# Performance work log

Measured on AMD Instinct MI355X. Metric: run time of the kernel, lower is better.

Reference implementation:

```python
"""One inference step (1 layer) of a hybrid decoder: parallel short gated convolution + mLSTM
matrix memory branches merged by per-channel sigmoid gates, then a squared-ReLU MLP, with
DeepNorm post-LayerNorm residuals. One set of weights serves two request groups.

Inputs:
  x_prompt    (BATCH, SEQ, D_MODEL)        new sequences, positions 0..SEQ-1
  x_sample    (DEC_BATCH, DEC_SEQ, D_MODEL) new tokens at positions PAST_LEN..PAST_LEN+DEC_SEQ-1
  state_conv  (DEPTH, DEC_BATCH, CONV_W-1, D_CONV)    last 2 rows of the conv input C*(W_h x)
  state_C     (DEPTH, DEC_BATCH, N_HEADS, D_HEAD, D_HEAD) stabilised mLSTM matrix memory (k x v)
  state_n     (DEPTH, DEC_BATCH, N_HEADS, D_HEAD)     stabilised mLSTM normaliser vector
  state_m     (DEPTH, DEC_BATCH, N_HEADS)             mLSTM running-max stabiliser
  weights with leading DEPTH axis (see setup_inputs).
Output tuple:
  (y_prompt (BATCH,SEQ,D_MODEL), y_sample (DEC_BATCH,DEC_SEQ,D_MODEL),
   conv_prompt (DEPTH,BATCH,CONV_W-1,D_CONV), conv_sample (DEPTH,DEC_BATCH,CONV_W-1,D_CONV),
   C_prompt (DEPTH,BATCH,N_HEADS,D_HEAD,D_HEAD), C_sample (DEPTH,DEC_BATCH,N_HEADS,D_HEAD,D_HEAD),
   n_prompt (DEPTH,BATCH,N_HEADS,D_HEAD), n_sample (DEPTH,DEC_BATCH,N_HEADS,D_HEAD),
   m_prompt (DEPTH,BATCH,N_HEADS), m_sample (DEPTH,DEC_BATCH,N_HEADS))
"""
import jax, jax.numpy as jnp
from jax import lax

D_MODEL = 1024
BATCH = 8
SEQ = 2048
DEPTH = 1
DEC_BATCH = 128
DEC_SEQ = 4

D_CONV = D_MODEL
CONV_W = 3
N_HEADS = 4
D_HEAD = D_MODEL // N_HEADS
D_MLSTM = N_HEADS * D_HEAD
D_FF = 4 * D_MODEL
CHUNK = 128
LN_EPS = 1e-5
ALPHA = (2.0 * DEPTH) ** 0.25
BETA = (8.0 * DEPTH) ** -0.25
F_BIAS_LO = 3.0
F_BIAS_HI = 6.0
D_IN = 3 * D_CONV + 4 * D_MLSTM + 2 * N_HEADS + 2 * D_MODEL


def _split_points():
    sizes = (D_CONV, D_CONV, D_CONV, D_MLSTM, D_MLSTM, D_MLSTM, D_MLSTM,
             N_HEADS, N_HEADS, D_MODEL, D_MODEL)
    pts, acc = [], 0
    for s in sizes[:-1]:
        acc += s
        pts.append(acc)
    return pts


def layer_norm(x, g, b):
    xf = x.astype(jnp.float32)
    mu = jnp.mean(xf, axis=-1, keepdims=True)
    xc = xf - mu
    var = jnp.mean(xc * xc, axis=-1, keepdims=True)
    y = xc * lax.rsqrt(var + LN_EPS) * g.astype(jnp.float32) + b.astype(jnp.float32)
    return y.astype(x.dtype)


def short_conv(u, buf, w):
    """Causal depthwise conv of width CONV_W. u (B,T,Dc), buf (B,CONV_W-1,Dc), w (CONV_W,Dc)."""
    T = u.shape[1]
    up = jnp.concatenate([buf.astype(u.dtype), u], axis=1)
    y = up[:, 0:T] * w[0]
    for j in range(1, CONV_W):
        y = y + up[:, j:j + T] * w[j]
    return y, up[:, -(CONV_W - 1):]


def mlstm_chunkwise(q, k, v, logi, logf, C0, n0, m0, chunk):
    """Exact per-token mLSTM in chunkwise-parallel form with running-max stabiliser.
    q,k,v (B,T,H,D) f32; logi, logf (B,T,H) f32; C0 (B,H,D,D); n0 (B,H,D); m0 (B,H).
    Returns h (B,T,H,D) and final (C, n, m) in stabilised form."""
    Bsz, T, H, D = q.shape
    nc = T // chunk
    L = chunk

    def to_chunks(a):
        return a.reshape(Bsz, nc, L, H, D).transpose(1, 0, 3, 2, 4)

    def g_chunks(a):
        return a.reshape(Bsz, nc, L, H).transpose(1, 0, 3, 2)

    mask = jnp.tril(jnp.ones((L, L), dtype=bool))

    def step(carry, xs):
        C, n, m = carry
        qc, kc, vc, ic, fc = xs
        b = jnp.cumsum(fc, axis=-1)
        inter = b + m[..., None]
        Dm = b[..., :, None] - b[..., None, :] + ic[..., None, :]
        Dm = jnp.where(mask, Dm, -jnp.inf)
        m_t = jnp.maximum(inter, jnp.max(Dm, axis=-1))
        w_inter = jnp.exp(inter - m_t)
        S = jnp.einsum('bhtd,bhsd->bhts', qc, kc) * jnp.exp(Dm - m_t[..., None])
        num = (w_inter[..., None] * jnp.einsum('bhtd,bhdv->bhtv', qc, C)
               + jnp.einsum('bhts,bhsv->bhtv', S, vc))
        den = w_inter * jnp.einsum('bhtd,bhd->bht', qc, n) + jnp.sum(S, axis=-1)
        h = num / jnp.maximum(jnp.abs(den), jnp.exp(-m_t))[..., None]
        m_new = m_t[..., -1]
        decay = jnp.exp(b[..., -1] + m - m_new)
        ws = jnp.exp(ic + b[..., -1:] - b - m_new[..., None])
        C_new = decay[..., None, None] * C + jnp.einsum('bhs,bhsd,bhsv->bhdv', ws, kc, vc)
        n_new = decay[..., None] * n + jnp.einsum('bhs,bhsd->bhd', ws, kc)
        return (C_new, n_new, m_new), h

    (C, n, m), hs = lax.scan(step, (C0, n0, m0),
                             (to_chunks(q), to_chunks(k), to_chunks(v), g_chunks(logi), g_chunks(logf)))
    h = hs.transpose(1, 0, 3, 2, 4).reshape(Bsz, T, H, D)
    return h, C, n, m


def hybrid_layer(x, conv_buf, C0, n0, m0, chunk, w_in, b_gate, conv_w, w_conv_out, mh_g,
                 w_m_out, w_o, ln1_g, ln1_b, w_ff1, w_ff2, ln2_g, ln2_b):
    Bsz, T, _ = x.shape
    f32 = jnp.float32
    z = x @ w_in
    (bg, cg, hc, q, k, v, o, ig, fg, gc, gm) = jnp.split(z, _split_points(), axis=-1)
    conv, new_buf = short_conv(cg * hc, conv_buf, conv_w)
    y_conv = (bg * conv) @ w_conv_out
    qf = q.reshape(Bsz, T, N_HEADS, D_HEAD).astype(f32)
    kf = k.reshape(Bsz, T, N_HEADS, D_HEAD).astype(f32) * (D_HEAD ** -0.5)
    vf = v.reshape(Bsz, T, N_HEADS, D_HEAD).astype(f32)
    bgf = b_gate.astype(f32)
    logi = ig.astype(f32) + bgf[:N_HEADS]
    logf = jax.nn.log_sigmoid(fg.astype(f32) + bgf[N_HEADS:])
    h, C, n, m = mlstm_chunkwise(qf, kf, vf, logi, logf, C0.astype(f32), n0.astype(f32),
                                 m0.astype(f32), chunk)
    mu = jnp.mean(h, axis=-1, keepdims=True)
    hc_ = h - mu
    h = hc_ * lax.rsqrt(jnp.mean(hc_ * hc_, axis=-1, keepdims=True) + LN_EPS)
    h = h.reshape(Bsz, T, D_MLSTM) * mh_g.astype(f32) * jax.nn.sigmoid(o.astype(f32))
    y_m = h.astype(x.dtype) @ w_m_out
    merged = jax.nn.sigmoid(gc) * y_conv + jax.nn.sigmoid(gm) * y_m
    x1 = layer_norm(ALPHA * x + merged @ w_o, ln1_g, ln1_b)
    hid = jnp.square(jax.nn.relu(x1 @ w_ff1))
    x2 = layer_norm(ALPHA * x1 + hid @ w_ff2, ln2_g, ln2_b)
    dt = x.dtype
    return x2, new_buf.astype(dt), C.astype(dt), n.astype(dt), m.astype(dt)


def setup_inputs(seed: int = 0) -> dict:
    key = jax.random.key(seed)
    ks = jax.random.split(key, 24)
    nrm = lambda kk, shape, s: jax.random.normal(kk, shape, jnp.float32) * s
    f_bias = jnp.linspace(F_BIAS_LO, F_BIAS_HI, N_HEADS, dtype=jnp.float32)
    b_gate = jnp.concatenate([
        nrm(ks[9], (DEPTH, N_HEADS), 0.1),
        f_bias[None, :] + nrm(ks[10], (DEPTH, N_HEADS), 0.1)], axis=-1)
    return {
        "x_prompt": nrm(ks[0], (BATCH, SEQ, D_MODEL), 1.0),
        "x_sample": nrm(ks[1], (DEC_BATCH, DEC_SEQ, D_MODEL), 1.0),
        "state_conv": nrm(ks[2], (DEPTH, DEC_BATCH, CONV_W - 1, D_CONV), 1.0),
        "state_C": nrm(ks[3], (DEPTH, DEC_BATCH, N_HEADS, D_HEAD, D_HEAD), 0.1),
        "state_n": nrm(ks[4], (DEPTH, DEC_BATCH, N_HEADS, D_HEAD), 0.1),
        "state_m": 1.0 + nrm(ks[5], (DEPTH, DEC_BATCH, N_HEADS), 0.5),
        "w_in": nrm(ks[6], (DEPTH, D_MODEL, D_IN), D_MODEL ** -0.5),
        "b_gate": b_gate,
        "conv_w": nrm(ks[7], (DEPTH, CONV_W, D_CONV), CONV_W ** -0.5),
        "w_conv_out": nrm(ks[8], (DEPTH, D_CONV, D_MODEL), BETA * D_CONV ** -0.5),
        "mh_g": 1.0 + nrm(ks[11], (DEPTH, D_MLSTM), 0.02),
        "w_m_out": nrm(ks[12], (DEPTH, D_MLSTM, D_MODEL), BETA * D_MLSTM ** -0.5),
        "w_o": nrm(ks[13], (DEPTH, D_MODEL, D_MODEL), BETA * D_MODEL ** -0.5),
        "ln1_g": 1.0 + nrm(ks[14], (DEPTH, D_MODEL), 0.02),
        "ln1_b": nrm(ks[15], (DEPTH, D_MODEL), 0.02),
        "w_ff1": nrm(ks[16], (DEPTH, D_MODEL, D_FF), BETA * D_MODEL ** -0.5),
        "w_ff2": nrm(ks[17], (DEPTH, D_FF, D_MODEL), BETA * D_FF ** -0.5),
        "ln2_g": 1.0 + nrm(ks[18], (DEPTH, D_MODEL), 0.02),
        "ln2_b": nrm(ks[19], (DEPTH, D_MODEL), 0.02),
    }


def reference(x_prompt, x_sample, state_conv, state_C, state_n, state_m, w_in, b_gate, conv_w,
              w_conv_out, mh_g, w_m_out, w_o, ln1_g, ln1_b, w_ff1, w_ff2, ln2_g, ln2_b):
    dt = x_prompt.dtype
    chunk_p = CHUNK if SEQ % CHUNK == 0 else SEQ
    xp, xs = x_prompt, x_sample
    cp_l, cs_l, Cp_l, Cs_l, np_l, ns_l, mp_l, ms_l = [], [], [], [], [], [], [], []
    for l in range(DEPTH):
        params = (w_in[l], b_gate[l], conv_w[l], w_conv_out[l], mh_g[l], w_m_out[l], w_o[l],
                  ln1_g[l], ln1_b[l], w_ff1[l], w_ff2[l], ln2_g[l], ln2_b[l])
        xp, cp, Cp, np_, mp = hybrid_layer(
            xp, jnp.zeros((BATCH, CONV_W - 1, D_CONV), dt),
            jnp.zeros((BATCH, N_HEADS, D_HEAD, D_HEAD), jnp.float32),
            jnp.zeros((BATCH, N_HEADS, D_HEAD), jnp.float32),
            jnp.zeros((BATCH, N_HEADS), jnp.float32), chunk_p, *params)
        xs, cs, Cs, ns, ms = hybrid_layer(
            xs, state_conv[l], state_C[l], state_n[l], state_m[l], DEC_SEQ, *params)
        cp_l.append(cp); cs_l.append(cs); Cp_l.append(Cp); Cs_l.append(Cs)
        np_l.append(np_); ns_l.append(ns); mp_l.append(mp); ms_l.append(ms)
    return (xp, xs, jnp.stack(cp_l), jnp.stack(cs_l), jnp.stack(Cp_l), jnp.stack(Cs_l),
            jnp.stack(np_l), jnp.stack(ns_l), jnp.stack(mp_l), jnp.stack(ms_l))
```

## Files before the change

### kernel.hip

```cpp
#include <hip/hip_runtime.h>
#include <hip/hip_cooperative_groups.h>
#include <cstdio>
namespace cg = cooperative_groups;

#ifndef PHMASK
#define PHMASK 1023
#endif
#ifndef MK_MULTI
#define MK_MULTI 0
#endif

#define LAS __attribute__((address_space(3)))
typedef unsigned short bf16_t;
typedef short bf16x8 __attribute__((ext_vector_type(8)));
typedef float f32x4 __attribute__((ext_vector_type(4)));
typedef float f32x2 __attribute__((ext_vector_type(2)));
typedef unsigned u32x4 __attribute__((ext_vector_type(4)));
typedef unsigned u32x2 __attribute__((ext_vector_type(2)));

constexpr int DM = 1024, NPROMPT = 8 * 2048, NSAMPLE = 128 * 4, NTOK = NPROMPT + NSAMPLE;
constexpr int SEQ = 2048, NH = 4, DH = 256, DFF = 4096, DIN = 9224, NZ = 9216, ZC = 5120;
constexpr float ALPHA = 1.189207115002721f;
constexpr float LN_EPS = 1e-5f;
constexpr int Z_BG = 0, Z_U = 1024, Z_O = 2048, Z_GC = 3072, Z_GM = 4096;
// ... 74 lines not shown
    asm volatile("s_waitcnt vmcnt(0)" ::: "memory");
    __syncthreads();
    if (threadIdx.x == 0) {
        unsigned* bar = b.bar;
        __builtin_amdgcn_s_waitcnt(0);
        unsigned nloc = b.st[0], nx = b.st[1];
        if (nloc == 0u) { xcd_barrier_complete(bar, b.x, nloc, nx); b.st[0] = nloc; b.st[1] = nx; }
        const unsigned old = xb_add(&bar[XB_XSUB(b.x)], 1u);
        const unsigned gen = old / nloc;
        if (old + 1u == (gen + 1u) * nloc) {
            __builtin_amdgcn_fence(__ATOMIC_RELEASE, "agent");
            asm volatile("s_waitcnt vmcnt(0)" ::: "memory");
            const unsigned og = xb_add(&bar[XB_TOP], 1u);
            const unsigned tg = og / nx;
            if (og + 1u == (tg + 1u) * nx) xb_add(&bar[XB_TOPGEN], 1u);
            else XB_SPIN(xb_ld(&bar[XB_TOPGEN]) == tg, bar);
            __builtin_amdgcn_fence(__ATOMIC_ACQUIRE, "agent");
            xb_add(&bar[XB_XGEN(b.x)], 1u);
            asm volatile("s_waitcnt vmcnt(0)" ::: "memory");
        } else {
            XB_SPIN(xb_ld(&bar[XB_XGEN(b.x)]) == gen, bar);
            __builtin_amdgcn_fence(__ATOMIC_ACQUIRE, "agent");
            asm volatile("s_waitcnt vmcnt(0)" ::: "memory");
        }
    }
    __syncthreads();
}

namespace pg8 {
constexpr int BM = 256, BK = 64, HALF = 128, HTB = HALF * BK * 2, NXCD = 8, WGM = 8;
__host__ __device__ __forceinline__ int lds_byte(int r, int c) { const int st = (r >> 4) * 2 + (c >> 5), rr = r & 15, cc = c & 31, ob = rr * 64 + cc * 2; return st * 1024 + (ob ^ (((ob >> 9) & 1) << 5)); }
__host__ __device__ __forceinline__ void stage_rc(int b, int& R, int& C) { const int st = b / 1024, sb = b % 1024, swz = sb ^ (((sb >> 9) & 1) << 5); R = (st >> 1) * 16 + swz / 64; C = (st & 1) * 32 + (swz % 64) / 2; }
__host__ __device__ __forceinline__ int perm32(int rho) { const int n = rho >> 4, i = rho & 15; return 8 * (i >> 2) + 4 * n + (i & 3); }
struct Unit { int pm, pn; };
struct Gemm { const bf16_t* A; const bf16_t* Bt; int M, N, K; };
struct StaticOrder {
    int nM, nN, nwg, G, c;
    __device__ void init(int M, int N, int G_, int c_) { nM = M / BM; nN = N / BM; nwg = nM * nN; G = G_; c = c_; }
    __device__ bool next(int i, Unit& u) const {
        const long L = (long)i * G + c; if (L >= nwg) return false;
        int wgid = (int)L; { const int q = nwg / NXCD, r = nwg % NXCD, xcd = wgid % NXCD, off = wgid / NXCD; wgid = (xcd < r ? xcd * (q + 1) : r * (q + 1) + (xcd - r) * q) + off; }
        const int nig = WGM * nN, gid = wgid / nig, fm = gid * WGM, gsz = (nM - fm) < WGM ? (nM - fm) : WGM;
        u.pm = fm + ((wgid % nig) % gsz); u.pn = (wgid % nig) / gsz; return true;
    }
};

template <class Epi>
__device__ __forceinline__ void gemm_phase(LAS unsigned char* lds, const Gemm g, const StaticOrder& S, const Epi& E) {
    const int tid = threadIdx.x, wid = __builtin_amdgcn_readfirstlane(tid >> 6), lane = tid & 63, wr = wid >> 2, wc = wid & 3, fr = lane & 15, fq = lane >> 4;
    const int K = g.K, nt = K / BK;
    unsigned voffA[2], voffB[2];
#pragma unroll
    for (int i = 0; i < 2; ++i) { int R, C; stage_rc(tid * 16 + i * 8192, R, C); const int Rb = (R & ~31) + perm32(R & 31);
        voffA[i] = (unsigned)(R * K + C) * 2u; voffB[i] = (unsigned)(Rb * K + C) * 2u; }
    const size_t kstep = (size_t)(BK * 2);
    const size_t hstep = (size_t)HALF * K * 2;
    const size_t tstep = 2 * hstep;
    const unsigned ldsw = (unsigned)wid * 1024u;
    const int aoff = lds_byte(wr * 64 + fr, fq * 8), boff = lds_byte(wc * 32 + fr, fq * 8);
#define PG8_SA(b, h) (((b) * 2 + (h)) * HTB)
#define PG8_SB(b, h) ((4 + (b) * 2 + (h)) * HTB)
#define PG8_STAGE(bufoff, gbase, voff) do { _Pragma("unroll") for (int _i = 0; _i < 2; ++_i) \
        __builtin_amdgcn_global_load_lds((const unsigned*)((const char*)(gbase) + (voff)[_i]), (LAS unsigned*)(lds + (bufoff) + ldsw + _i * 8192), 16, 0, 0); } while (0)
#define PG8_LDA(dst, b, h) do { _Pragma("unroll") for (int m = 0; m < 4; ++m) _Pragma("unroll") for (int k = 0; k < 2; ++k) dst[m][k] = *(const LAS bf16x8*)(lds + PG8_SA(b, h) + aoff + m * 2048 + k * 1024); } while (0)
#define PG8_LDB(dst, b, h) do { _Pragma("unroll") for (int n = 0; n < 2; ++n) _Pragma("unroll") for (int k = 0; k < 2; ++k) dst[n][k] = *(const LAS bf16x8*)(lds + PG8_SB(b, h) + boff + n * 2048 + k * 1024); } while (0)
#define PG8_MMA(ai, bj, At, Bt) do { __builtin_amdgcn_s_setprio(1); _Pragma("unroll") for (int m = 0; m < 4; ++m) _Pragma("unroll") for (int n = 0; n < 2; ++n) _Pragma("unroll") for (int k = 0; k < 2; ++k) \
        acc[ai][bj][m][n] = __builtin_amdgcn_mfma_f32_16x16x32_bf16(Bt[n][k], At[m][k], acc[ai][bj][m][n], 0, 0, 0); __builtin_amdgcn_s_setprio(0); } while (0)
#define PG8_WAIT_V(n) asm volatile("s_waitcnt vmcnt(" #n ")" ::: "memory")
#define PG8_WAIT_L(n) asm volatile("s_waitcnt lgkmcnt(" #n ")" ::: "memory")
#define PG8_BAR __builtin_amdgcn_s_barrier()
#define PG8_SCHED __builtin_amdgcn_sched_barrier(0)
    Unit cur, nxt; int ui = 0;
    if (!S.next(0, cur)) return;
    f32x4 acc[2][2][4][2];
#pragma unroll
    for (int a = 0; a < 2; ++a)
#pragma unroll
        for (int b = 0; b < 2; ++b)
#pragma unroll
            for (int m = 0; m < 4; ++m)
#pragma unroll
                for (int n = 0; n < 2; ++n) acc[a][b][m][n] = (f32x4){0.f, 0.f, 0.f, 0.f};
    bf16x8 At[4][2], B0[2][2], B1[2][2];
    const char* cA = (const char*)g.A + (size_t)cur.pm * tstep; const char* cB = (const char*)g.Bt + (size_t)cur.pn * tstep;
    PG8_STAGE(PG8_SB(0, 0), cB, voffB); PG8_STAGE(PG8_SA(0, 0), cA, voffA); PG8_STAGE(PG8_SB(0, 1), cB + hstep, voffB); PG8_STAGE(PG8_SA(0, 1), cA + hstep, voffA);
    if (wr == 1) PG8_BAR;
    PG8_WAIT_V(4); PG8_BAR;
    PG8_STAGE(PG8_SB(1, 0), cB + kstep, voffB); PG8_STAGE(PG8_SA(1, 0), cA + kstep, voffA); PG8_STAGE(PG8_SB(1, 1), cB + hstep + kstep, voffB);
    PG8_WAIT_V(6); PG8_BAR;
    for (;;) {
        const bool has_next = S.next(ui + 1, nxt);
        const char* nA = has_next ? (const char*)g.A + (size_t)nxt.pm * tstep : cA; const char* nB = has_next ? (const char*)g.Bt + (size_t)nxt.pn * tstep : cB;
        for (int t = 0; t < nt; t += 2) {
            const bool last = (t == nt - 2);
            const char* a1 = cA + (size_t)(t + 1) * kstep;
            const char* a2 = last ? nA : cA + (size_t)(t + 2) * kstep; const char* b2 = last ? nB : cB + (size_t)(t + 2) * kstep;
            const char* a3 = a2 + kstep; const char* b3 = b2 + kstep;
            PG8_LDB(B0, 0, 0); PG8_SCHED; PG8_LDA(At, 0, 0); PG8_STAGE(PG8_SA(1, 1), a1 + hstep, voffA);
            PG8_WAIT_L(8); PG8_BAR; PG8_WAIT_L(0); PG8_MMA(0, 0, At, B0); PG8_BAR; PG8_SCHED;
            PG8_LDB(B1, 0, 1); PG8_STAGE(PG8_SB(0, 0), b2, voffB);
            PG8_BAR; PG8_WAIT_L(0); PG8_MMA(0, 1, At, B1); PG8_BAR;
            PG8_LDA(At, 0, 1); PG8_STAGE(PG8_SA(0, 0), a2, voffA);
            PG8_BAR; PG8_WAIT_L(0); PG8_MMA(1, 0, At, B0); PG8_BAR; PG8_SCHED;
            PG8_STAGE(PG8_SB(0, 1), b2 + hstep, voffB);
            PG8_WAIT_V(6); PG8_BAR; PG8_MMA(1, 1, At, B1); PG8_BAR;
            PG8_LDB(B0, 1, 0); PG8_SCHED; PG8_LDA(At, 1, 0); PG8_STAGE(PG8_SA(0, 1), a2 + hstep, voffA);
            PG8_WAIT_L(8); PG8_BAR; PG8_WAIT_L(0); PG8_MMA(0, 0, At, B0); PG8_BAR; PG8_SCHED;
            PG8_LDB(B1, 1, 1); PG8_STAGE(PG8_SB(1, 0), b3, voffB);
            PG8_BAR; PG8_WAIT_L(0); PG8_MMA(0, 1, At, B1); PG8_BAR;
            PG8_LDA(At, 1, 1); PG8_STAGE(PG8_SA(1, 0), a3, voffA);
            PG8_BAR; PG8_WAIT_L(0); PG8_MMA(1, 0, At, B0); PG8_BAR; PG8_SCHED;
            PG8_STAGE(PG8_SB(1, 1), b3 + hstep, voffB);
            PG8_WAIT_V(6); PG8_BAR; PG8_MMA(1, 1, At, B1); PG8_BAR;
        }
        E(acc, cur, wr, wc, fr, fq);
        if (!has_next) break;
#pragma unroll
        for (int a = 0; a < 2; ++a)
#pragma unroll
            for (int b = 0; b < 2; ++b)
#pragma unroll
                for (int m = 0; m < 4; ++m)
#pragma unroll
                    for (int n = 0; n < 2; ++n) acc[a][b][m][n] = (f32x4){0.f, 0.f, 0.f, 0.f};
        cur = nxt; cA = nA; cB = nB; ++ui;
// ... 48 lines not shown
                }
            EPI_LOOP_END
            return;
        }
        const int zc0 = pn < 4 ? pn * 256 : Z_O + (pn - 24) * 256;
        const bool sg = pn >= 24;
        EPI_LOOP_BEGIN
            f32x4 a0 = v0, a1 = v1;
            if (sg) {
#pragma unroll
                for (int j = 0; j < 4; ++j) { a0[j] = sigmoidf_(a0[j]); a1[j] = sigmoidf_(a1[j]); }
            }
            u32x4 w; w.x = cvt_pk_bf16(a0[0], a0[1]); w.y = cvt_pk_bf16(a0[2], a0[3]); w.z = cvt_pk_bf16(a1[0], a1[1]); w.w = cvt_pk_bf16(a1[2], a1[3]);
            *(u32x4*)(Z + (size_t)row * ZC + zc0 + lc) = w;
        EPI_LOOP_END
    }
};
struct EpiGate {
    bf16_t* O; const bf16_t* T; const bf16_t* Z; int gcol; int add;
    __device__ __forceinline__ void operator()(const f32x4 (&acc)[2][2][4][2], const Unit& u, int wr, int wc, int fr, int fq) const {
        EPI_LOOP_BEGIN
            const int col = u.pn * 256 + lc;
            const u32x4 gw = *(const u32x4*)(Z + (size_t)row * ZC + gcol + col);
            f32x4 a0, a1;
            a0[0] = bf_lo(gw.x) * v0[0]; a0[1] = bf_hi(gw.x) * v0[1]; a0[2] = bf_lo(gw.y) * v0[2]; a0[3] = bf_hi(gw.y) * v0[3];
            a1[0] = bf_lo(gw.z) * v1[0]; a1[1] = bf_hi(gw.z) * v1[1]; a1[2] = bf_lo(gw.w) * v1[2]; a1[3] = bf_hi(gw.w) * v1[3];
            if (add) { const u32x4 tw = *(const u32x4*)(T + (size_t)row * DM + col);
                a0[0] += bf_lo(tw.x); a0[1] += bf_hi(tw.x); a0[2] += bf_lo(tw.y); a0[3] += bf_hi(tw.y); a1[0] += bf_lo(tw.z); a1[1] += bf_hi(tw.z); a1[2] += bf_lo(tw.w); a1[3] += bf_hi(tw.w); }
            u32x4 w; w.x = cvt_pk_bf16(a0[0], a0[1]); w.y = cvt_pk_bf16(a0[2], a0[3]); w.z = cvt_pk_bf16(a1[0], a1[1]); w.w = cvt_pk_bf16(a1[2], a1[3]);
            *(u32x4*)(O + (size_t)row * DM + col) = w;
        EPI_LOOP_END
    }
};
struct EpiResX {
    float* R; const float* xp; const float* xs;
    __device__ __forceinline__ void operator()(const f32x4 (&acc)[2][2][4][2], const Unit& u, int wr, int wc, int fr, int fq) const {
        EPI_LOOP_BEGIN
            const int col = u.pn * 256 + lc;
            const float* xr = (row < NPROMPT ? xp + (size_t)row * DM : xs + (size_t)(row - NPROMPT) * DM) + col;
            const f32x4 x0 = *(const f32x4*)xr, x1 = *(const f32x4*)(xr + 4);
            *(f32x4*)(R + (size_t)row * DM + col) = x0 * ALPHA + v0; *(f32x4*)(R + (size_t)row * DM + col + 4) = x1 * ALPHA + v1;
        EPI_LOOP_END
    }
};
struct EpiResB {
    float* R; const bf16_t* X1;
    __device__ __forceinline__ void operator()(const f32x4 (&acc)[2][2][4][2], const Unit& u, int wr, int wc, int fr, int fq) const {
        EPI_LOOP_BEGIN
            const int col = u.pn * 256 + lc;
            const u32x4 xw = *(const u32x4*)(X1 + (size_t)row * DM + col);
            f32x4 a0, a1;
            a0[0] = bf_lo(xw.x) * ALPHA + v0[0]; a0[1] = bf_hi(xw.x) * ALPHA + v0[1]; a0[2] = bf_lo(xw.y) * ALPHA + v0[2]; a0[3] = bf_hi(xw.y) * ALPHA + v0[3];
            a1[0] = bf_lo(xw.z) * ALPHA + v1[0]; a1[1] = bf_hi(xw.z) * ALPHA + v1[1]; a1[2] = bf_lo(xw.w) * ALPHA + v1[2]; a1[3] = bf_hi(xw.w) * ALPHA + v1[3];
            *(f32x4*)(R + (size_t)row * DM + col) = a0; *(f32x4*)(R + (size_t)row * DM + col + 4) = a1;
        EPI_LOOP_END
    }
};
struct EpiHid {
    bf16_t* Hd;
    __device__ __forceinline__ void operator()(const f32x4 (&acc)[2][2][4][2], const Unit& u, int wr, int wc, int fr, int fq) const {
        EPI_LOOP_BEGIN
            const int col = u.pn * 256 + lc;
            f32x4 a0, a1;
#pragma unroll
            for (int j = 0; j < 4; ++j) { const float r0 = fmaxf(v0[j], 0.f), r1 = fmaxf(v1[j], 0.f); a0[j] = r0 * r0; a1[j] = r1 * r1; }
            u32x4 w; w.x = cvt_pk_bf16(a0[0], a0[1]); w.y = cvt_pk_bf16(a0[2], a0[3]); w.z = cvt_pk_bf16(a1[0], a1[1]); w.w = cvt_pk_bf16(a1[2], a1[3]);
            *(u32x4*)(Hd + (size_t)row * DFF + col) = w;
        EPI_LOOP_END
    }
};

__device__ __forceinline__ void transpose_item(const float* W, int ldw, int K, int src0, bf16_t* WT, int dst0, int kb, float scale, LAS float* scr, int lane) {
    const int k0 = kb * 64;
#pragma unroll 8
    for (int i = 0; i < 32; ++i) { const int kk = 2 * i + (lane >> 5); scr[kk * 33 + (lane & 31)] = W[(size_t)(k0 + kk) * ldw + src0 + (lane & 31)]; }
    LDS_WAIT();
    const int c = lane & 7;
#pragma unroll
    for (int j = 0; j < 4; ++j) { const int n = (lane >> 3) + 8 * j; const LAS float* s = scr + (8 * c) * 33 + n;
        u32x4 o; o.x = cvt_pk_bf16(s[0 * 33] * scale, s[1 * 33] * scale); o.y = cvt_pk_bf16(s[2 * 33] * scale, s[3 * 33] * scale);
// ... 72 lines not shown
    vp = *(const u32x4*)(VH + (size_t)vs_s * 256 + j0 + vs_q * 8);
#pragma unroll
    for (int kk = 0; kk < 8; ++kk) qf[kk] = *(const bf16x8*)(QH + (size_t)(16 * wid + li) * 256 + kk * 32 + kg * 8);
    if (wid == 0) { gi0 = G[(size_t)lane * 8 + h]; gf0 = G[(size_t)lane * 8 + 4 + h]; gi1 = G[(size_t)(64 + lane) * 8 + h]; gf1 = G[(size_t)(64 + lane) * 8 + 4 + h]; }
    for (int c = 0; c < 16; ++c) {
        const int t0 = c * 128, tn = (c < 15 ? c + 1 : c) * 128;
        if (wid == 0) {
            float b0 = gf0, b1 = gf1;
#pragma unroll
            for (int o = 1; o < 64; o <<= 1) { const float x0 = __shfl_up(b0, o), x1 = __shfl_up(b1, o); if (lane >= o) { b0 += x0; b1 += x1; } }
            b1 += __shfl(b0, 63);
            const float a0 = gi0 - b0, a1 = gi1 - b1;
            float p0 = a0, p1 = a1;
#pragma unroll
            for (int o = 1; o < 64; o <<= 1) { const float x0 = __shfl_up(p0, o), x1 = __shfl_up(p1, o); if (lane >= o) { p0 = fmaxf(p0, x0); p1 = fmaxf(p1, x1); } }
            p1 = fmaxf(p1, __shfl(p0, 63));
            sA[lane] = a0; sA[64 + lane] = a1; sG[lane] = fmaxf(m_prev, p0); sG[64 + lane] = fmaxf(m_prev, p1); sB[lane] = b0; sB[64 + lane] = b1;
            gi0 = G[(size_t)(tn + lane) * 8 + h]; gf0 = G[(size_t)(tn + lane) * 8 + 4 + h]; gi1 = G[(size_t)(tn + 64 + lane) * 8 + h]; gf1 = G[(size_t)(tn + 64 + lane) * 8 + 4 + h];
        }
        __syncthreads();
        const float g_last = sG[127], b_last = sB[127];
#pragma unroll
        for (int i = 0; i < 8; ++i) { const int pc = i * 512 + tid, row = pc >> 5, c8 = pc & 31; *(LAS u32x4*)(Ksh + row * KS_LD + c8 * 8) = kp[i]; }
        {
            const float wsv = __expf(sA[vs_s] - g_last);
            const unsigned vw[4] = {vp.x, vp.y, vp.z, vp.w};
#pragma unroll
            for (int e = 0; e < 4; ++e) { const int j = vs_q * 8 + 2 * e; const float lo = bf_lo(vw[e]), hi = bf_hi(vw[e]);
                VTsh[j * VT_LD + vs_s] = (bf16_t)(vw[e] & 0xffff); VTsh[(j + 1) * VT_LD + vs_s] = (bf16_t)(vw[e] >> 16);
                const unsigned sw = cvt_pk_bf16(lo * wsv, hi * wsv);
                VWsh[j * VT_LD + vs_s] = (bf16_t)(sw & 0xffff); VWsh[(j + 1) * VT_LD + vs_s] = (bf16_t)(sw >> 16); }
            if (vs_q == 0) VWsh[32 * VT_LD + vs_s] = (bf16_t)(cvt_pk_bf16(wsv, 0.f) & 0xffff);
        }
#pragma unroll
        for (int i = 0; i < 8; ++i) kp[i] = *(const u32x4*)(KH + (size_t)tn * 256 + (size_t)(i * 512 + tid) * 8);
        vp = *(const u32x4*)(VH + (size_t)(tn + vs_s) * 256 + j0 + vs_q * 8);
        __syncthreads();
        bf16x8 ktf[2][4];
#pragma unroll
        for (int db = 0; db < 2; ++db)
#pragma unroll
            for (int k2 = 0; k2 < 4; ++k2) ktf[db][k2] = *(const bf16x8*)(KT + (size_t)((2 * wid + db) * 16 + li) * SEQ + t0 + k2 * 32 + kg * 8);
        {
            const int t_loc = 16 * wid + li;
            const float g_t = sG[t_loc], b_t = sB[t_loc];
            f32x4 ST[8];
#pragma unroll
            for (int sb = 0; sb < 8; ++sb) { ST[sb] = (f32x4){0.f, 0.f, 0.f, 0.f};
                if (sb <= wid) {
#pragma unroll
                    for (int kk = 0; kk < 8; ++kk) { const bf16x8 kf = *(const LAS bf16x8*)(Ksh + (sb * 16 + li) * KS_LD + kk * 32 + kg * 8);
                        ST[sb] = __builtin_amdgcn_mfma_f32_16x16x32_bf16(kf, qf[kk], ST[sb], 0, 0, 0); }
                    const f32x4 av = *(const LAS f32x4*)(sA + sb * 16 + kg * 4);
#pragma unroll
                    for (int r = 0; r < 4; ++r) { const float wgt = __expf(av[r] - g_t); const bool ok = (sb < wid) || (kg * 4 + r <= li); ST[sb][r] = ok ? ST[sb][r] * wgt : 0.f; }
                } }
            f32x4 nt[3], it[3];
#pragma unroll
            for (int jb = 0; jb < 3; ++jb) { nt[jb] = (f32x4){0.f, 0.f, 0.f, 0.f}; it[jb] = (f32x4){0.f, 0.f, 0.f, 0.f}; }
#pragma unroll
            for (int k2 = 0; k2 < 4; ++k2) if (2 * k2 <= wid) {
                u32x4 pw; pw.x = cvt_pk_bf16(ST[2 * k2][0], ST[2 * k2][1]); pw.y = cvt_pk_bf16(ST[2 * k2][2], ST[2 * k2][3]);
                pw.z = cvt_pk_bf16(ST[2 * k2 + 1][0], ST[2 * k2 + 1][1]); pw.w = cvt_pk_bf16(ST[2 * k2 + 1][2], ST[2 * k2 + 1][3]);
                bf16x8 pf; __builtin_memcpy(&pf, &pw, 16);
#pragma unroll
                for (int jb = 0; jb < 3; ++jb) { const LAS bf16_t* vr = VTsh + (jb * 16 + li) * VT_LD + k2 * 32 + kg * 4;
                    u32x4 vw4; const u32x2 lo = *(const LAS u32x2*)vr, hi = *(const LAS u32x2*)(vr + 16); vw4.x = lo.x; vw4.y = lo.y; vw4.z = hi.x; vw4.w = hi.y;
                    bf16x8 vf; __builtin_memcpy(&vf, &vw4, 16);
                    nt[jb] = __builtin_amdgcn_mfma_f32_16x16x32_bf16(vf, pf, nt[jb], 0, 0, 0); } }
#pragma unroll
            for (int kk = 0; kk < 8; ++kk)
#pragma unroll
                for (int jb = 0; jb < 3; ++jb) { const bf16x8 cf = *(const LAS bf16x8*)(CTsh + (jb * 16 + li) * KS_LD + kk * 32 + kg * 8);
                    it[jb] = __builtin_amdgcn_mfma_f32_16x16x32_bf16(cf, qf[kk], it[jb], 0, 0, 0); }
#pragma unroll
            for (int kk = 0; kk < 8; ++kk) qf[kk] = *(const bf16x8*)(QH + (size_t)(tn + 16 * wid + li) * 256 + kk * 32 + kg * 8);
            const float w_int = __expf(m_prev - g_t);
#pragma unroll
            for (int jb = 0; jb < 3; ++jb) nt[jb] = nt[jb] + it[jb] * w_int;
            const float den = __shfl(nt[2][0], li);
            const float rden = 1.0f / fmaxf(fabsf(den), __expf(-(b_t + g_t)));
#pragma unroll
            for (int jb = 0; jb < 2; ++jb) { u32x2 w; w.x = cvt_pk_bf16(nt[jb][0] * rden, nt[jb][1] * rden); w.y = cvt_pk_bf16(nt[jb][2] * rden, nt[jb][3] * rden);
                *(u32x2*)(H + (size_t)(b * SEQ + t0 + t_loc) * DM + h * 256 + j0 + jb * 16 + kg * 4) = w; }
        }
        __syncthreads();
        {
            const float decay = __expf(m_prev - g_last);
#pragma unroll
            for (int db = 0; db < 2; ++db)
#pragma unroll
                for (int jb = 0; jb < 3; ++jb) Cacc[db][jb] = Cacc[db][jb] * decay;
#pragma unroll
            for (int k2 = 0; k2 < 4; ++k2)
// ... 147 lines not shown
        for (int j = 0; j < 4; ++j) { const int r = rb + j * rstep; if (r < NTOK) conv_unit(p, Z, AC, r, ch, cw, uw[j], bw[j], w1[j], w2[j]); }
    }
}

__device__ __forceinline__ void hn_items(const Params& p) {
    const bf16_t* Z = (const bf16_t*)(p.ws + WS_Z); const bf16_t* H = (const bf16_t*)(p.ws + WS_H); bf16_t* HN = (bf16_t*)(p.ws + WS_HN);
    const int lane = threadIdx.x & 63, gw = blockIdx.x * 8 + (threadIdx.x >> 6), NGW = gridDim.x * 8, c0 = lane * 16;
    f32x4 mg[4];
#pragma unroll
    for (int j = 0; j < 4; ++j) mg[j] = *(const f32x4*)(p.mh_g + c0 + 4 * j);
    for (int r = gw; r < NTOK; r += NGW) {
        const u32x4 h0 = *(const u32x4*)(H + (size_t)r * DM + c0), h1 = *(const u32x4*)(H + (size_t)r * DM + c0 + 8);
        const u32x4 o0 = *(const u32x4*)(Z + (size_t)r * ZC + Z_O + c0), o1 = *(const u32x4*)(Z + (size_t)r * ZC + Z_O + c0 + 8);
        const unsigned hw[8] = {h0.x, h0.y, h0.z, h0.w, h1.x, h1.y, h1.z, h1.w}, ow[8] = {o0.x, o0.y, o0.z, o0.w, o1.x, o1.y, o1.z, o1.w};
        float v[16]; float s = 0.f;
#pragma unroll
        for (int e = 0; e < 8; ++e) { v[2 * e] = bf_lo(hw[e]); v[2 * e + 1] = bf_hi(hw[e]); s += v[2 * e] + v[2 * e + 1]; }
        s += __shfl_xor(s, 1); s += __shfl_xor(s, 2); s += __shfl_xor(s, 4); s += __shfl_xor(s, 8);
        const float mean = s * (1.0f / 256.0f); float q = 0.f;
#pragma unroll
        for (int e = 0; e < 16; ++e) { v[e] -= mean; q += v[e] * v[e]; }
        q += __shfl_xor(q, 1); q += __shfl_xor(q, 2); q += __shfl_xor(q, 4); q += __shfl_xor(q, 8);
        const float rstd = 1.0f / sqrtf(q * (1.0f / 256.0f) + LN_EPS);
        unsigned ww[8];
#pragma unroll
        for (int e = 0; e < 8; ++e) { const float g0 = mg[(2 * e) >> 2][(2 * e) & 3], g1 = mg[(2 * e + 1) >> 2][(2 * e + 1) & 3];
            ww[e] = cvt_pk_bf16(v[2 * e] * rstd * g0 * bf_lo(ow[e]), v[2 * e + 1] * rstd * g1 * bf_hi(ow[e])); }
        u32x4 w0, w1; w0.x = ww[0]; w0.y = ww[1]; w0.z = ww[2]; w0.w = ww[3]; w1.x = ww[4]; w1.y = ww[5]; w1.z = ww[6]; w1.w = ww[7];
        *(u32x4*)(HN + (size_t)r * DM + c0) = w0; *(u32x4*)(HN + (size_t)r * DM + c0 + 8) = w1;
    }
}

template <bool OUT_F32>
__device__ __forceinline__ void ln_rows(const float* R, const float* gam, const float* bet, void* out) {
    const int lane = threadIdx.x & 63, gw = blockIdx.x * 8 + (threadIdx.x >> 6), NGW = gridDim.x * 8;
    f32x4 gv[4], bv[4];
#pragma unroll
    for (int j = 0; j < 4; ++j) { gv[j] = *(const f32x4*)(gam + j * 256 + lane * 4); bv[j] = *(const f32x4*)(bet + j * 256 + lane * 4); }
    for (int r = gw; r < NTOK; r += NGW) {
        f32x4 v[4]; float s = 0.f;
#pragma unroll
        for (int j = 0; j < 4; ++j) { v[j] = *(const f32x4*)(R + (size_t)r * DM + j * 256 + lane * 4); s += (v[j][0] + v[j][1]) + (v[j][2] + v[j][3]); }
        const float mean = wave_sum(s) * (1.0f / DM); float q = 0.f;
#pragma unroll
        for (int j = 0; j < 4; ++j) { v[j] = v[j] - mean; q += (v[j][0] * v[j][0] + v[j][1] * v[j][1]) + (v[j][2] * v[j][2] + v[j][3] * v[j][3]); }
        const float rstd = 1.0f / sqrtf(wave_sum(q) * (1.0f / DM) + LN_EPS);
#pragma unroll
        for (int j = 0; j < 4; ++j) { const f32x4 y = v[j] * rstd * gv[j] + bv[j];
            if (OUT_F32) *(f32x4*)((float*)out + (size_t)r * DM + j * 256 + lane * 4) = y;
            else { u32x2 w; w.x = cvt_pk_bf16(y[0], y[1]); w.y = cvt_pk_bf16(y[2], y[3]); *(u32x2*)((bf16_t*)out + (size_t)r * DM + j * 256 + lane * 4) = w; } }
    }
}

__global__ void __launch_bounds__(512, 2) mega(Params p) {
    extern __shared__ __attribute__((aligned(16))) unsigned char shm_raw[];
    LAS unsigned char* lds = (LAS unsigned char*)shm_raw;
    const int G = gridDim.x, c = blockIdx.x;
    unsigned char* ws = p.ws;
    volatile LAS unsigned* xst = (volatile LAS unsigned*)(lds + 131072);
    if (threadIdx.x == 0) { xst[0] = 0u; xst[1] = 0u; }
    __syncthreads();
    const XcdBarrier xb = xcd_barrier_post((unsigned*)(ws + WS_BAR), xst);
    if (p.ph_hi > 64) cg::this_grid().sync();
#if MK_MULTI
#define PH_SYNC(k)
#else
#define PH_SYNC(k) do { if (p.ph_lo <= (k) && (k) + 1 < p.ph_hi) xcd_barrier(xb); } while (0)
#endif
#define PH_ON(k) (((PHMASK >> (k)) & 1) && p.ph_lo <= (k) && (k) < p.ph_hi)
#ifndef REPMASK
#define REPMASK 0
#endif
    if (PH_ON(0)) phase0(p, lds);
    PH_SYNC(0);
    if (PH_ON(1)) { pg8::StaticOrder S; S.init(NTOK, NZ, G, c); pg8::Gemm g{(const bf16_t*)(ws + WS_XB), (const bf16_t*)(ws + WS_WIN), NTOK, NZ, DM};
        EpiZ E{(bf16_t*)(ws + WS_Z), (bf16_t*)(ws + WS_QKV), (bf16_t*)(ws + WS_KT)}; pg8::gemm_phase(lds, g, S, E); }
    PH_SYNC(1);
    if (PH_ON(2)) {
        for (int it = c; it < 256; it += G) { const int xcd = it & 7, idx = it >> 3; mlstm_prompt_item(p, lds, xcd * 4 + (idx >> 3), idx & 7); }
        for (int it = c; it < 512; it += G) mlstm_sample_item(p, lds, it);
        conv_items(p);
    }
    PH_SYNC(2);
    if (PH_ON(3)) { hn_items(p);
        pg8::StaticOrder S; S.init(NTOK, DM, G, c); pg8::Gemm g{(const bf16_t*)(ws + WS_AC), (const bf16_t*)(ws + WS_WC), NTOK, DM, DM};
        EpiGate E{(bf16_t*)(ws + WS_XB), nullptr, (const bf16_t*)(ws + WS_Z), Z_GC, 0}; pg8::gemm_phase(lds, g, S, E); }
    PH_SYNC(3);
    if (PH_ON(4)) { pg8::StaticOrder S; S.init(NTOK, DM, G, c); pg8::Gemm g{(const bf16_t*)(ws + WS_HN), (const bf16_t*)(ws + WS_WM), NTOK, DM, DM};
        EpiGate E{(bf16_t*)(ws + WS_AC), (const bf16_t*)(ws + WS_XB), (const bf16_t*)(ws + WS_Z), Z_GM, 1}; pg8::gemm_phase(lds, g, S, E); }
    PH_SYNC(4);
    if (PH_ON(5)) { pg8::StaticOrder S; S.init(NTOK, DM, G, c); pg8::Gemm g{(const bf16_t*)(ws + WS_AC), (const bf16_t*)(ws + WS_WO), NTOK, DM, DM};
        EpiResX E{(float*)(ws + WS_R), p.xp, p.xs}; pg8::gemm_phase(lds, g, S, E); }
    PH_SYNC(5);
    if (PH_ON(6)) ln_rows<false>((const float*)(ws + WS_R), p.ln1g, p.ln1b, ws + WS_H);
    PH_SYNC(6);
    if (PH_ON(7)) { pg8::StaticOrder S; S.init(NTOK, DFF, G, c); pg8::Gemm g{(const bf16_t*)(ws + WS_H), (const bf16_t*)(ws + WS_W1), NTOK, DFF, DM};
        EpiHid E{(bf16_t*)(ws + WS_HID)}; pg8::gemm_phase(lds, g, S, E); }
    PH_SYNC(7);
    if (PH_ON(8)) { pg8::StaticOrder S; S.init(NTOK, DM, G, c); pg8::Gemm g{(const bf16_t*)(ws + WS_HID), (const bf16_t*)(ws + WS_W2), NTOK, DM, DFF};
        EpiResB E{(float*)(ws + WS_R), (const bf16_t*)(ws + WS_H)}; pg8::gemm_phase(lds, g, S, E); }
    PH_SYNC(8);
    if (PH_ON(9)) ln_rows<true>((const float*)(ws + WS_R), p.ln2g, p.ln2b, p.out + O_Y);
#if MK_MULTI
    if (p.ph_lo == 11) { for (int it = c; it < 512; it += G) mlstm_sample_item(p, lds, it); }
    if (p.ph_lo == 12) conv_items(p);
#endif
}

extern "C" void kernel_launch(void* const* d_in, const int* in_sizes, int n_in, void* d_out, int out_size, void* d_ws, size_t ws_size, hipStream_t stream) {
    static int grid = 0;
    if (grid == 0) {
        if (n_in != 19 || ws_size < WS_END) { fprintf(stderr, "kernel_launch: unexpected inputs (n_in %d, ws %zu, need %zu)\n", n_in, ws_size, (size_t)WS_END); grid = -1; return; }
        int dev = 0, cus = 0, per_cu = 0;
        hipGetDevice(&dev); hipDeviceGetAttribute(&cus, hipDeviceAttributeMultiprocessorCount, dev);
        hipFuncSetAttribute((const void*)mega, hipFuncAttributeMaxDynamicSharedMemorySize, LDS_BYTES);
        hipOccupancyMaxActiveBlocksPerMultiprocessor(&per_cu, (const void*)mega, 512, LDS_BYTES);
        if (per_cu < 1 || cus < 1) { fprintf(stderr, "kernel_launch: occupancy query says %d blocks/CU on %d CUs\n", per_cu, cus); grid = -1; return; }
        grid = cus;
    }
    if (grid < 0) return;
    Params p{};
    const float** f = (const float**)&p;
    for (int i = 0; i < 19; ++i) f[i] = (const float*)d_in[i];
    p.out = (float*)d_out; p.ws = (unsigned char*)d_ws;
#if MK_MULTI
    for (int ph = 0; ph < 10; ++ph) for (int rep = 0; rep < ((REPMASK >> ph) & 1) + 1; ++rep) { p.ph_lo = ph; p.ph_hi = ph + 1; hipLaunchKernelGGL(mega, dim3(grid), dim3(512), LDS_BYTES, stream, p); }
#ifdef EXTRA_PH
    { p.ph_lo = EXTRA_PH; p.ph_hi = EXTRA_PH + 1; hipLaunchKernelGGL(mega, dim3(grid), dim3(512), LDS_BYTES, stream, p); }
#endif
#else
    p.ph_lo = 0; p.ph_hi = 10;
    if (hipMemsetAsync((char*)d_ws + WS_BAR, 0, 16384, stream) != hipSuccess) { fprintf(stderr, "memset failed\n"); return; }
    void* args[] = {&p};
    hipError_t e = hipLaunchCooperativeKernel((const void*)mega, dim3(grid), dim3(512), args, LDS_BYTES, stream);
    if (e != hipSuccess) fprintf(stderr, "cooperative launch failed: %s (grid %d)\n", hipGetErrorString(e), grid);
#endif
}
```

Before: 1.287 ms.

## Split-K the sample-row tiles of output GEMMs and restructure mLSTM causal score loop

The sample-token rows (the last two M-tiles) of the W_o and W_ff2 GEMMs are now split along K into 4 and 16 slabs, with partial sums written to a workspace and reduced inside the following LayerNorm pass. The residual add for those rows moves into the LayerNorm too. This is meant to spread the small tail work across more workgroups and shorten the per-phase critical path. Separately, the mLSTM prompt kernel drops its per-wave triangular skip in favour of a uniform, fully unrolled MFMA loop, and the next K/V prefetch moves later. The split adds extra fp32 slab traffic and wastes some MFMAs on masked blocks.

```diff
diff --git a/kernel.hip b/kernel.hip
--- a/kernel.hip
+++ b/kernel.hip
@@ -130,23 +130,33 @@
 __host__ __device__ __forceinline__ int lds_byte(int r, int c) { const int st = (r >> 4) * 2 + (c >> 5), rr = r & 15, cc = c & 31, ob = rr * 64 + cc * 2; return st * 1024 + (ob ^ (((ob >> 9) & 1) << 5)); }
 __host__ __device__ __forceinline__ void stage_rc(int b, int& R, int& C) { const int st = b / 1024, sb = b % 1024, swz = sb ^ (((sb >> 9) & 1) << 5); R = (st >> 1) * 16 + swz / 64; C = (st & 1) * 32 + (swz % 64) / 2; }
 __host__ __device__ __forceinline__ int perm32(int rho) { const int n = rho >> 4, i = rho & 15; return 8 * (i >> 2) + 4 * n + (i & 3); }
-struct Unit { int pm, pn; };
+struct Unit { int pm, pn, k0, nt, ks; };
 struct Gemm { const bf16_t* A; const bf16_t* Bt; int M, N, K; };
 struct StaticOrder {
-    int nM, nN, nwg, G, c;
-    __device__ void init(int M, int N, int G_, int c_) { nM = M / BM; nN = N / BM; nwg = nM * nN; G = G_; c = c_; }
+    int nM, nN, nwg, G, c, kt;
+    __device__ void init(int M, int N, int K, int G_, int c_) { nM = M / BM; nN = N / BM; nwg = nM * nN; G = G_; c = c_; kt = K / BK; }
     __device__ bool next(int i, Unit& u) const {
         const long L = (long)i * G + c; if (L >= nwg) return false;
         int wgid = (int)L; { const int q = nwg / NXCD, r = nwg % NXCD, xcd = wgid % NXCD, off = wgid / NXCD; wgid = (xcd < r ? xcd * (q + 1) : r * (q + 1) + (xcd - r) * q) + off; }
         const int nig = WGM * nN, gid = wgid / nig, fm = gid * WGM, gsz = (nM - fm) < WGM ? (nM - fm) : WGM;
-        u.pm = fm + ((wgid % nig) % gsz); u.pn = (wgid % nig) / gsz; return true;
+        u.pm = fm + ((wgid % nig) % gsz); u.pn = (wgid % nig) / gsz; u.k0 = 0; u.nt = kt; u.ks = -1; return true;
     }
 };
-
-template <class Epi>
-__device__ __forceinline__ void gemm_phase(LAS unsigned char* lds, const Gemm g, const StaticOrder& S, const Epi& E) {
+struct SplitOrder {
+    StaticOrder so; int NS, ntk;
+    __device__ void init(int K, int NS_, int G_, int c_) { so.init(NPROMPT, DM, K, G_, c_); NS = NS_; ntk = K / (BK * NS_); }
+    __device__ bool next(int i, Unit& u) const {
+        const long L = (long)i * so.G + so.c;
+        if (L < so.nwg) return so.next(i, u);
+        const int e = (int)(L - so.nwg); if (e >= 8 * NS) return false;
+        const int tile = e / NS, ks = e % NS; u.pm = 64 + (tile >> 2); u.pn = tile & 3; u.k0 = ks * ntk * BK; u.nt = ntk; u.ks = ks; return true;
+    }
+};
+
+template <class Epi, class Sched>
+__device__ __forceinline__ void gemm_phase(LAS unsigned char* lds, const Gemm g, const Sched& S, const Epi& E) {
     const int tid = threadIdx.x, wid = __builtin_amdgcn_readfirstlane(tid >> 6), lane = tid & 63, wr = wid >> 2, wc = wid & 3, fr = lane & 15, fq = lane >> 4;
-    const int K = g.K, nt = K / BK;
+    const int K = g.K;
     unsigned voffA[2], voffB[2];
 #pragma unroll
     for (int i = 0; i < 2; ++i) { int R, C; stage_rc(tid * 16 + i * 8192, R, C); const int Rb = (R & ~31) + perm32(R & 31);
@@ -180,7 +190,7 @@
 #pragma unroll
                 for (int n = 0; n < 2; ++n) acc[a][b][m][n] = (f32x4){0.f, 0.f, 0.f, 0.f};
     bf16x8 At[4][2], B0[2][2], B1[2][2];
-    const char* cA = (const char*)g.A + (size_t)cur.pm * tstep; const char* cB = (const char*)g.Bt + (size_t)cur.pn * tstep;
+    const char* cA = (const char*)g.A + (size_t)cur.pm * tstep + (size_t)cur.k0 * 2; const char* cB = (const char*)g.Bt + (size_t)cur.pn * tstep + (size_t)cur.k0 * 2;
     PG8_STAGE(PG8_SB(0, 0), cB, voffB); PG8_STAGE(PG8_SA(0, 0), cA, voffA); PG8_STAGE(PG8_SB(0, 1), cB + hstep, voffB); PG8_STAGE(PG8_SA(0, 1), cA + hstep, voffA);
     if (wr == 1) PG8_BAR;
     PG8_WAIT_V(4); PG8_BAR;
@@ -188,7 +198,8 @@
     PG8_WAIT_V(6); PG8_BAR;
     for (;;) {
         const bool has_next = S.next(ui + 1, nxt);
-        const char* nA = has_next ? (const char*)g.A + (size_t)nxt.pm * tstep : cA; const char* nB = has_next ? (const char*)g.Bt + (size_t)nxt.pn * tstep : cB;
+        const char* nA = has_next ? (const char*)g.A + (size_t)nxt.pm * tstep + (size_t)nxt.k0 * 2 : cA; const char* nB = has_next ? (const char*)g.Bt + (size_t)nxt.pn * tstep + (size_t)nxt.k0 * 2 : cB;
+        const int nt = cur.nt;
         for (int t = 0; t < nt; t += 2) {
             const bool last = (t == nt - 2);
             const char* a1 = cA + (size_t)(t + 1) * kstep;
@@ -303,9 +314,16 @@
         EPI_LOOP_END
     }
 };
+#define EPI_SLAB_PATH \
+        if (u.ks >= 0) { float* sl = SL + (size_t)u.ks * NSAMPLE * DM; \
+            EPI_LOOP_BEGIN \
+                float* dp = sl + (size_t)(row - NPROMPT) * DM + u.pn * 256 + lc; *(f32x4*)dp = v0; *(f32x4*)(dp + 4) = v1; \
+            EPI_LOOP_END \
+            return; }
 struct EpiResX {
-    float* R; const float* xp; const float* xs;
+    float* R; const float* xp; const float* xs; float* SL;
     __device__ __forceinline__ void operator()(const f32x4 (&acc)[2][2][4][2], const Unit& u, int wr, int wc, int fr, int fq) const {
+        EPI_SLAB_PATH
         EPI_LOOP_BEGIN
             const int col = u.pn * 256 + lc;
             const float* xr = (row < NPROMPT ? xp + (size_t)row * DM : xs + (size_t)(row - NPROMPT) * DM) + col;
@@ -315,8 +333,9 @@
     }
 };
 struct EpiResB {
-    float* R; const bf16_t* X1;
+    float* R; const bf16_t* X1; float* SL;
     __device__ __forceinline__ void operator()(const f32x4 (&acc)[2][2][4][2], const Unit& u, int wr, int wc, int fr, int fq) const {
+        EPI_SLAB_PATH
         EPI_LOOP_BEGIN
             const int col = u.pn * 256 + lc;
             const u32x4 xw = *(const u32x4*)(X1 + (size_t)row * DM + col);
@@ -455,9 +474,6 @@
                 VWsh[j * VT_LD + vs_s] = (bf16_t)(sw & 0xffff); VWsh[(j + 1) * VT_LD + vs_s] = (bf16_t)(sw >> 16); }
             if (vs_q == 0) VWsh[32 * VT_LD + vs_s] = (bf16_t)(cvt_pk_bf16(wsv, 0.f) & 0xffff);
         }
-#pragma unroll
-        for (int i = 0; i < 8; ++i) kp[i] = *(const u32x4*)(KH + (size_t)tn * 256 + (size_t)(i * 512 + tid) * 8);
-        vp = *(const u32x4*)(VH + (size_t)(tn + vs_s) * 256 + j0 + vs_q * 8);
         __syncthreads();
         bf16x8 ktf[2][4];
 #pragma unroll
@@ -469,20 +485,27 @@
             const float g_t = sG[t_loc], b_t = sB[t_loc];
             f32x4 ST[8];
 #pragma unroll
-            for (int sb = 0; sb < 8; ++sb) { ST[sb] = (f32x4){0.f, 0.f, 0.f, 0.f};
-                if (sb <= wid) {
-#pragma unroll
-                    for (int kk = 0; kk < 8; ++kk) { const bf16x8 kf = *(const LAS bf16x8*)(Ksh + (sb * 16 + li) * KS_LD + kk * 32 + kg * 8);
-                        ST[sb] = __builtin_amdgcn_mfma_f32_16x16x32_bf16(kf, qf[kk], ST[sb], 0, 0, 0); }
-                    const f32x4 av = *(const LAS f32x4*)(sA + sb * 16 + kg * 4);
-#pragma unroll
-                    for (int r = 0; r < 4; ++r) { const float wgt = __expf(av[r] - g_t); const bool ok = (sb < wid) || (kg * 4 + r <= li); ST[sb][r] = ok ? ST[sb][r] * wgt : 0.f; }
-                } }
+            for (int sb = 0; sb < 8; ++sb) ST[sb] = (f32x4){0.f, 0.f, 0.f, 0.f};
+#pragma unroll
+            for (int kk = 0; kk < 8; ++kk) {
+                bf16x8 kf[8];
+#pragma unroll
+                for (int sb = 0; sb < 8; ++sb) kf[sb] = *(const LAS bf16x8*)(Ksh + (sb * 16 + li) * KS_LD + kk * 32 + kg * 8);
+#pragma unroll
+                for (int sb = 0; sb < 8; ++sb) ST[sb] = __builtin_amdgcn_mfma_f32_16x16x32_bf16(kf[sb], qf[kk], ST[sb], 0, 0, 0);
+            }
+#pragma unroll
+            for (int sb = 0; sb < 8; ++sb) { const f32x4 av = *(const LAS f32x4*)(sA + sb * 16 + kg * 4);
+#pragma unroll
+                for (int r = 0; r < 4; ++r) { const float wgt = __expf(av[r] - g_t); const bool ok = (sb * 16 + kg * 4 + r) <= t_loc; ST[sb][r] = ok ? ST[sb][r] * wgt : 0.f; } }
+#pragma unroll
+            for (int i = 0; i < 8; ++i) kp[i] = *(const u32x4*)(KH + (size_t)tn * 256 + (size_t)(i * 512 + tid) * 8);
+            vp = *(const u32x4*)(VH + (size_t)(tn + vs_s) * 256 + j0 + vs_q * 8);
             f32x4 nt[3], it[3];
 #pragma unroll
             for (int jb = 0; jb < 3; ++jb) { nt[jb] = (f32x4){0.f, 0.f, 0.f, 0.f}; it[jb] = (f32x4){0.f, 0.f, 0.f, 0.f}; }
 #pragma unroll
-            for (int k2 = 0; k2 < 4; ++k2) if (2 * k2 <= wid) {
+            for (int k2 = 0; k2 < 4; ++k2) {
                 u32x4 pw; pw.x = cvt_pk_bf16(ST[2 * k2][0], ST[2 * k2][1]); pw.y = cvt_pk_bf16(ST[2 * k2][2], ST[2 * k2][3]);
                 pw.z = cvt_pk_bf16(ST[2 * k2 + 1][0], ST[2 * k2 + 1][1]); pw.w = cvt_pk_bf16(ST[2 * k2 + 1][2], ST[2 * k2 + 1][3]);
                 bf16x8 pf; __builtin_memcpy(&pf, &pw, 16);
@@ -696,15 +719,26 @@
 }
 
 template <bool OUT_F32>
-__device__ __forceinline__ void ln_rows(const float* R, const float* gam, const float* bet, void* out) {
+__device__ __forceinline__ void ln_rows(const float* R, const float* gam, const float* bet, void* out, const float* SL, int NS, const float* xs, const bf16_t* X1) {
     const int lane = threadIdx.x & 63, gw = blockIdx.x * 8 + (threadIdx.x >> 6), NGW = gridDim.x * 8;
     f32x4 gv[4], bv[4];
 #pragma unroll
     for (int j = 0; j < 4; ++j) { gv[j] = *(const f32x4*)(gam + j * 256 + lane * 4); bv[j] = *(const f32x4*)(bet + j * 256 + lane * 4); }
     for (int r = gw; r < NTOK; r += NGW) {
         f32x4 v[4]; float s = 0.f;
-#pragma unroll
-        for (int j = 0; j < 4; ++j) { v[j] = *(const f32x4*)(R + (size_t)r * DM + j * 256 + lane * 4); s += (v[j][0] + v[j][1]) + (v[j][2] + v[j][3]); }
+        if (r < NPROMPT) {
+#pragma unroll
+            for (int j = 0; j < 4; ++j) v[j] = *(const f32x4*)(R + (size_t)r * DM + j * 256 + lane * 4);
+        } else {
+            const int rs = r - NPROMPT;
+#pragma unroll
+            for (int j = 0; j < 4; ++j) { const int cc = j * 256 + lane * 4;
+                if (xs) v[j] = *(const f32x4*)(xs + (size_t)rs * DM + cc) * ALPHA;
+                else { const u32x2 w = *(const u32x2*)(X1 + (size_t)r * DM + cc); v[j] = (f32x4){bf_lo(w.x), bf_hi(w.x), bf_lo(w.y), bf_hi(w.y)} * ALPHA; }
+                for (int k = 0; k < NS; ++k) v[j] += *(const f32x4*)(SL + ((size_t)k * NSAMPLE + rs) * DM + cc); }
+        }
+#pragma unroll
+        for (int j = 0; j < 4; ++j) s += (v[j][0] + v[j][1]) + (v[j][2] + v[j][3]);
         const float mean = wave_sum(s) * (1.0f / DM); float q = 0.f;
 #pragma unroll
         for (int j = 0; j < 4; ++j) { v[j] = v[j] - mean; q += (v[j][0] * v[j][0] + v[j][1] * v[j][1]) + (v[j][2] * v[j][2] + v[j][3] * v[j][3]); }
@@ -737,7 +771,7 @@
 #endif
     if (PH_ON(0)) phase0(p, lds);
     PH_SYNC(0);
-    if (PH_ON(1)) { pg8::StaticOrder S; S.init(NTOK, NZ, G, c); pg8::Gemm g{(const bf16_t*)(ws + WS_XB), (const bf16_t*)(ws + WS_WIN), NTOK, NZ, DM};
+    if (PH_ON(1)) { pg8::StaticOrder S; S.init(NTOK, NZ, DM, G, c); pg8::Gemm g{(const bf16_t*)(ws + WS_XB), (const bf16_t*)(ws + WS_WIN), NTOK, NZ, DM};
         EpiZ E{(bf16_t*)(ws + WS_Z), (bf16_t*)(ws + WS_QKV), (bf16_t*)(ws + WS_KT)}; pg8::gemm_phase(lds, g, S, E); }
     PH_SYNC(1);
     if (PH_ON(2)) {
@@ -747,27 +781,28 @@
     }
     PH_SYNC(2);
     if (PH_ON(3)) { hn_items(p);
-        pg8::StaticOrder S; S.init(NTOK, DM, G, c); pg8::Gemm g{(const bf16_t*)(ws + WS_AC), (const bf16_t*)(ws + WS_WC), NTOK, DM, DM};
+        pg8::StaticOrder S; S.init(NTOK, DM, DM, G, c); pg8::Gemm g{(const bf16_t*)(ws + WS_AC), (const bf16_t*)(ws + WS_WC), NTOK, DM, DM};
         EpiGate E{(bf16_t*)(ws + WS_XB), nullptr, (const bf16_t*)(ws + WS_Z), Z_GC, 0}; pg8::gemm_phase(lds, g, S, E); }
     PH_SYNC(3);
-    if (PH_ON(4)) { pg8::StaticOrder S; S.init(NTOK, DM, G, c); pg8::Gemm g{(const bf16_t*)(ws + WS_HN), (const bf16_t*)(ws + WS_WM), NTOK, DM, DM};
+    if (PH_ON(4)) { pg8::StaticOrder S; S.init(NTOK, DM, DM, G, c); pg8::Gemm g{(const bf16_t*)(ws + WS_HN), (const bf16_t*)(ws + WS_WM), NTOK, DM, DM};
         EpiGate E{(bf16_t*)(ws + WS_AC), (const bf16_t*)(ws + WS_XB), (const bf16_t*)(ws + WS_Z), Z_GM, 1}; pg8::gemm_phase(lds, g, S, E); }
     PH_SYNC(4);
-    if (PH_ON(5)) { pg8::StaticOrder S; S.init(NTOK, DM, G, c); pg8::Gemm g{(const bf16_t*)(ws + WS_AC), (const bf16_t*)(ws + WS_WO), NTOK, DM, DM};
-        EpiResX E{(float*)(ws + WS_R), p.xp, p.xs}; pg8::gemm_phase(lds, g, S, E); }
+    if (PH_ON(5)) { pg8::SplitOrder S; S.init(DM, 4, G, c); pg8::Gemm g{(const bf16_t*)(ws + WS_AC), (const bf16_t*)(ws + WS_WO), NTOK, DM, DM};
+        EpiResX E{(float*)(ws + WS_R), p.xp, p.xs, (float*)(ws + WS_KT)}; pg8::gemm_phase(lds, g, S, E); }
     PH_SYNC(5);
-    if (PH_ON(6)) ln_rows<false>((const float*)(ws + WS_R), p.ln1g, p.ln1b, ws + WS_H);
+    if (PH_ON(6)) ln_rows<false>((const float*)(ws + WS_R), p.ln1g, p.ln1b, ws + WS_H, (const float*)(ws + WS_KT), 4, p.xs, nullptr);
     PH_SYNC(6);
-    if (PH_ON(7)) { pg8::StaticOrder S; S.init(NTOK, DFF, G, c); pg8::Gemm g{(const bf16_t*)(ws + WS_H), (const bf16_t*)(ws + WS_W1), NTOK, DFF, DM};
+    if (PH_ON(7)) { pg8::StaticOrder S; S.init(NTOK, DFF, DM, G, c); pg8::Gemm g{(const bf16_t*)(ws + WS_H), (const bf16_t*)(ws + WS_W1), NTOK, DFF, DM};
         EpiHid E{(bf16_t*)(ws + WS_HID)}; pg8::gemm_phase(lds, g, S, E); }
     PH_SYNC(7);
-    if (PH_ON(8)) { pg8::StaticOrder S; S.init(NTOK, DM, G, c); pg8::Gemm g{(const bf16_t*)(ws + WS_HID), (const bf16_t*)(ws + WS_W2), NTOK, DM, DFF};
-        EpiResB E{(float*)(ws + WS_R), (const bf16_t*)(ws + WS_H)}; pg8::gemm_phase(lds, g, S, E); }
+    if (PH_ON(8)) { pg8::SplitOrder S; S.init(DFF, 16, G, c); pg8::Gemm g{(const bf16_t*)(ws + WS_HID), (const bf16_t*)(ws + WS_W2), NTOK, DM, DFF};
+        EpiResB E{(float*)(ws + WS_R), (const bf16_t*)(ws + WS_H), (float*)(ws + WS_KT)}; pg8::gemm_phase(lds, g, S, E); }
     PH_SYNC(8);
-    if (PH_ON(9)) ln_rows<true>((const float*)(ws + WS_R), p.ln2g, p.ln2b, p.out + O_Y);
+    if (PH_ON(9)) ln_rows<true>((const float*)(ws + WS_R), p.ln2g, p.ln2b, p.out + O_Y, (const float*)(ws + WS_KT), 16, nullptr, (const bf16_t*)(ws + WS_H));
 #if MK_MULTI
     if (p.ph_lo == 11) { for (int it = c; it < 512; it += G) mlstm_sample_item(p, lds, it); }
     if (p.ph_lo == 12) conv_items(p);
+    if (p.ph_lo == 10) { for (int it = c; it < 256; it += G) { const int xcd = it & 7, idx = it >> 3; mlstm_prompt_item(p, lds, xcd * 4 + (idx >> 3), idx & 7); } }
 #endif
 }
 
```

Result: faster. 1.208 ms (-6.2%).
